# Kernel tuning notes

Measured on AMD Instinct MI355X. Metric: run time of the kernel, lower is better.

The kernel has to match this reference:

```python
"""Hybrid chunk-causal streaming-encoder block (Hymba-style parallel head groups).

One trunk layer (DEPTH = 1), over all SEQ positions at once:
  mod  = SiLU(c) @ W_ada + b_ada -> adaLN (shift, scale, gate) for the mixer and the FFN sub-layer
  h    = RMSNorm(x) * (1 + scale) + shift
  P    = h @ W_in  (single combined input projection; columns partitioned as
         [conv B | conv C | conv h | MLA q-latent | MLA kv-latent | MLA rotary key])
  conv group : B * causal_depthwise_conv3(C * h_conv)           (D_MODEL/2 channels, 8 groups)
  MLA group  : multi-head latent attention, low-rank q and kv, decoupled rotary key,
               block-causal chunk mask (CHUNK = 64), swept in 128-query blocks
  x    = x + gate * W_out(concat(groupRMS(conv), groupRMS(MLA)))
  h2   = RMSNorm(x) * (1 + scale2) + shift2
  x    = x + gate2 * PEER(h2)   (product-key retrieval over 128^2 single-neuron experts)
  y    = RMSNorm(x)

Inputs: x (BATCH, SEQ, D_MODEL) f32, c (BATCH, D_MODEL) f32, per-layer weights with leading DEPTH axis.
Output: (BATCH, SEQ, D_MODEL).
"""
import jax, jax.numpy as jnp
from jax import lax
import numpy as np

D_MODEL = 2048
BATCH = 4
SEQ = 2048
DEPTH = 1

CHUNK = 64
Q_BLOCK = 128
D_CONV = D_MODEL // 2
CONV_GROUPS = 8
CONV_K = 3
QK_NOPE = 128
QK_ROPE = 64
V_HEAD = 128
MLA_HEADS = (D_MODEL // 2) // V_HEAD
D_ATTN_OUT = MLA_HEADS * V_HEAD
Q_LORA = D_MODEL // 4
KV_LORA = D_MODEL // 4
ROPE_THETA = 10000.0
D_MIX = D_CONV + D_ATTN_OUT
IN_SPLIT_SIZES = (D_CONV, D_CONV, D_CONV, Q_LORA, KV_LORA, QK_ROPE)
IN_COLS = sum(IN_SPLIT_SIZES)
PEER_HEADS = 8
PEER_N_KEYS = 128
PEER_N_EXPERTS = PEER_N_KEYS * PEER_N_KEYS
PEER_QDIM = 256
PEER_TOPK = 16
PEER_TOKEN_BLOCK = 128
N_MOD = 6
EPS = 1e-6
NEG_INF = -1e30


def rms_norm(x, g):
    x32 = x.astype(jnp.float32)
    y = x32 * lax.rsqrt(jnp.mean(x32 * x32, axis=-1, keepdims=True) + EPS)
    return (y * g.astype(jnp.float32)).astype(x.dtype)


def group_rms_norm(x, g, n_groups):
    shp = x.shape
    xg = x.reshape(shp[:-1] + (n_groups, shp[-1] // n_groups)).astype(jnp.float32)
    y = xg * lax.rsqrt(jnp.mean(xg * xg, axis=-1, keepdims=True) + EPS)
    return (y.reshape(shp) * g.astype(jnp.float32)).astype(x.dtype)


def rope_tables(seq, dim):
    inv = 1.0 / (ROPE_THETA ** (jnp.arange(0, dim, 2, dtype=jnp.float32) / dim))
    ang = jnp.arange(seq, dtype=jnp.float32)[:, None] * inv[None, :]
    return jnp.cos(ang), jnp.sin(ang)


def apply_rope(x, cos, sin):
    x32 = x.astype(jnp.float32)
    x1, x2 = jnp.split(x32, 2, axis=-1)
    out = jnp.concatenate([x1 * cos - x2 * sin, x2 * cos + x1 * sin], axis=-1)
    return out.astype(x.dtype)


def short_conv_mixer(b_gate, c_gate, h, conv_w):
    z = c_gate * h
    seq = z.shape[1]
    zp = jnp.pad(z, ((0, 0), (CONV_K - 1, 0), (0, 0)))
    y = conv_w[0] * zp[:, 0:seq]
    for k in range(1, CONV_K):
        y = y + conv_w[k] * zp[:, k:k + seq]
    return b_gate * y


def mla_attention(q_lat, kv_lat, k_rope_raw, g_q_lat, w_uq, g_kv_lat, w_ukv):
    bsz, seq, _ = q_lat.shape
    q = (rms_norm(q_lat, g_q_lat) @ w_uq).reshape(bsz, seq, MLA_HEADS, QK_NOPE + QK_ROPE)
    q_nope, q_rope = q[..., :QK_NOPE], q[..., QK_NOPE:]
    kv = (rms_norm(kv_lat, g_kv_lat) @ w_ukv).reshape(bsz, seq, MLA_HEADS, QK_NOPE + V_HEAD)
    k_nope, v = kv[..., :QK_NOPE], kv[..., QK_NOPE:]
    cos, sin = rope_tables(seq, QK_ROPE)
    q_rope = apply_rope(q_rope, cos[None, :, None, :], sin[None, :, None, :])
    k_rope = apply_rope(k_rope_raw, cos[None], sin[None])
    scale = (QK_NOPE + QK_ROPE) ** -0.5
    chunk_id = jnp.arange(seq) // CHUNK
    outs = []
    for blk in range(seq // Q_BLOCK):
        q0, q1 = blk * Q_BLOCK, (blk + 1) * Q_BLOCK
        s = (jnp.einsum('bqhd,bkhd->bhqk', q_nope[:, q0:q1], k_nope[:, :q1])
             + jnp.einsum('bqhr,bkr->bhqk', q_rope[:, q0:q1], k_rope[:, :q1])).astype(jnp.float32) * scale
        mask = chunk_id[None, :q1] <= chunk_id[q0:q1, None]
        s = jnp.where(mask, s, NEG_INF)
        p = jax.nn.softmax(s, axis=-1).astype(v.dtype)
        outs.append(jnp.einsum('bhqk,bkhd->bqhd', p, v[:, :q1]))
    o = jnp.concatenate(outs, axis=1)
    return o.reshape(bsz, seq, D_ATTN_OUT)


def peer_ffn(h, w_q, sub_keys, u_tab, v_tab):
    bsz, seq, d = h.shape
    q = (h @ w_q).reshape(bsz, seq, PEER_HEADS, 2, PEER_QDIM // 2)
    scores = jnp.einsum('bshpd,hpnd->bshpn', q, sub_keys).astype(jnp.float32)
    top_v, top_i = lax.top_k(scores, PEER_TOPK)
    cand = top_v[..., 0, :, None] + top_v[..., 1, None, :]
    cand = cand.reshape(bsz, seq, PEER_HEADS, PEER_TOPK * PEER_TOPK)
    best_v, best_i = lax.top_k(cand, PEER_TOPK)
    i1 = jnp.take_along_axis(top_i[..., 0, :], best_i // PEER_TOPK, axis=-1)
    i2 = jnp.take_along_axis(top_i[..., 1, :], best_i % PEER_TOPK, axis=-1)
    expert = i1 * PEER_N_KEYS + i2
    gate = jax.nn.softmax(best_v, axis=-1).astype(h.dtype)
    n_sel = PEER_HEADS * PEER_TOPK
    n_blk = (bsz * seq) // PEER_TOKEN_BLOCK
    hb = h.reshape(n_blk, PEER_TOKEN_BLOCK, d)
    eb = expert.reshape(n_blk, PEER_TOKEN_BLOCK, n_sel)
    gb = gate.reshape(n_blk, PEER_TOKEN_BLOCK, n_sel)

    def token_block(args):
        hx, ids, g = args
        u = u_tab[ids]
        a = jnp.einsum('td,tnd->tn', hx, u)
        act = jax.nn.gelu(a, approximate=False) * g
        return jnp.einsum('tn,tnd->td', act, v_tab[ids])

    out = lax.map(token_block, (hb, eb, gb))
    return out.reshape(bsz, seq, d)


def setup_inputs(seed: int = 0) -> dict:
    key = jax.random.key(seed)
    ks = jax.random.split(key, 20)
    f32 = jnp.float32
    nrm = lambda k, shape, s: jax.random.normal(k, shape, f32) * s
    gain = lambda k, shape: 1.0 + 0.02 * jax.random.normal(k, shape, f32)
    L = DEPTH
    return {
        'x': jax.random.normal(ks[0], (BATCH, SEQ, D_MODEL), f32),
        'c': jax.random.normal(ks[1], (BATCH, D_MODEL), f32),
        'w_ada': nrm(ks[2], (L, D_MODEL, N_MOD * D_MODEL), 0.5 * D_MODEL ** -0.5),
        'b_ada': nrm(ks[3], (L, N_MOD * D_MODEL), 0.02),
        'g_norm_mix': gain(ks[4], (L, D_MODEL)),
        'w_in': nrm(ks[5], (L, D_MODEL, IN_COLS), D_MODEL ** -0.5),
        'conv_w': nrm(ks[6], (L, CONV_K, D_CONV), CONV_K ** -0.5),
        'g_q_lat': gain(ks[7], (L, Q_LORA)),
        'w_uq': nrm(ks[8], (L, Q_LORA, MLA_HEADS * (QK_NOPE + QK_ROPE)), Q_LORA ** -0.5),
        'g_kv_lat': gain(ks[9], (L, KV_LORA)),
        'w_ukv': nrm(ks[10], (L, KV_LORA, MLA_HEADS * (QK_NOPE + V_HEAD)), KV_LORA ** -0.5),
        'g_out_conv': gain(ks[11], (L, D_CONV)),
        'g_out_attn': gain(ks[12], (L, D_ATTN_OUT)),
        'w_out': nrm(ks[13], (L, D_MIX, D_MODEL), D_MIX ** -0.5),
        'g_norm_ffn': gain(ks[14], (L, D_MODEL)),
        'peer_w_q': nrm(ks[15], (L, D_MODEL, PEER_HEADS * PEER_QDIM), D_MODEL ** -0.5),
        'peer_sub_keys': nrm(ks[16], (L, PEER_HEADS, 2, PEER_N_KEYS, PEER_QDIM // 2), (PEER_QDIM // 2) ** -0.5),
        'peer_u': nrm(ks[17], (L, PEER_N_EXPERTS, D_MODEL), D_MODEL ** -0.5),
        'peer_v': nrm(ks[18], (L, PEER_N_EXPERTS, D_MODEL), PEER_HEADS ** -0.5),
        'g_final': gain(ks[19], (D_MODEL,)),
    }


def reference(x, c, w_ada, b_ada, g_norm_mix, w_in, conv_w, g_q_lat, w_uq, g_kv_lat, w_ukv,
              g_out_conv, g_out_attn, w_out, g_norm_ffn, peer_w_q, peer_sub_keys, peer_u, peer_v, g_final):
    split_at = np.cumsum(IN_SPLIT_SIZES)[:-1].tolist()
    c_act = jax.nn.silu(c)
    for l in range(DEPTH):
        mod = c_act @ w_ada[l] + b_ada[l]
        sh_m, sc_m, gt_m, sh_f, sc_f, gt_f = [m[:, None, :] for m in jnp.split(mod, N_MOD, axis=-1)]
        h = rms_norm(x, g_norm_mix[l]) * (1 + sc_m) + sh_m
        proj = h @ w_in[l]
        b_g, c_g, h_c, q_lat, kv_lat, k_rope_raw = jnp.split(proj, split_at, axis=-1)
        conv_out = short_conv_mixer(b_g, c_g, h_c, conv_w[l])
        attn_out = mla_attention(q_lat, kv_lat, k_rope_raw, g_q_lat[l], w_uq[l],
                                 g_kv_lat[l], w_ukv[l])
        merged = jnp.concatenate([group_rms_norm(conv_out, g_out_conv[l], CONV_GROUPS),
                                  group_rms_norm(attn_out, g_out_attn[l], MLA_HEADS)], axis=-1)
        x = x + gt_m * (merged @ w_out[l])
        h2 = rms_norm(x, g_norm_ffn[l]) * (1 + sc_f) + sh_f
        x = x + gt_f * peer_ffn(h2, peer_w_q[l], peer_sub_keys[l], peer_u[l], peer_v[l])
    return rms_norm(x, g_final)
```

## Files before the change

kernel.hip:

```cpp
#include <hip/hip_runtime.h>
#include <cstdio>
#include <cstdint>

#ifndef N_LAUNCH_PER_PHASE
#define N_LAUNCH_PER_PHASE 0
#endif

#define DI __device__ __forceinline__
typedef unsigned short u16;
typedef __attribute__((ext_vector_type(8))) short bf16x8;
typedef __attribute__((ext_vector_type(16))) float f32x16;
typedef __attribute__((ext_vector_type(2))) __bf16 bf2_t;
typedef __attribute__((ext_vector_type(2))) float f2_t;
typedef __attribute__((ext_vector_type(4))) unsigned u32x4;
typedef __attribute__((ext_vector_type(2))) unsigned u32x2;
#define MFMA(a, b, c) __builtin_amdgcn_mfma_f32_32x32x16_bf16((a), (b), (c), 0, 0, 0)

constexpr int T_ = 8192, D_ = 2048, S_ = 2048;
constexpr int INC = 4160;
constexpr float EPS = 1e-6f;
constexpr int NPH = 13;

constexpr size_t al256(size_t x) { return (x + 255) & ~(size_t)255; }
constexpr size_t WS_BAR = 0;
constexpr size_t WS_MOD = 32768;
constexpr size_t WS_ROPE = WS_MOD + al256(4 * 12288 * 4);
constexpr size_t WS_WINT = WS_ROPE + al256(2048 * 32 * 8);
constexpr size_t WS_WUQT = WS_WINT + al256((size_t)4224 * 2048 * 2);
constexpr size_t WS_WUKVT = WS_WUQT + al256((size_t)1536 * 512 * 2);
constexpr size_t WS_WOUTT = WS_WUKVT + al256((size_t)2048 * 512 * 2);
constexpr size_t WS_WQT = WS_WOUTT + al256((size_t)2048 * 2048 * 2);
constexpr size_t WS_SK = WS_WQT + al256((size_t)2048 * 2048 * 2);
constexpr size_t WS_U = WS_SK + al256((size_t)262144 * 2);
constexpr size_t WS_V = WS_U + al256((size_t)16384 * 2048);
constexpr size_t WS_H = WS_V + al256((size_t)16384 * 2048);
constexpr size_t WS_P = WS_H + al256((size_t)T_ * D_ * 2);
constexpr size_t WS_Q = WS_P + al256((size_t)T_ * INC * 2);
constexpr size_t WS_K = WS_Q + al256((size_t)T_ * 1536 * 2);
constexpr size_t WS_VT = WS_K + al256((size_t)T_ * 1536 * 2);
constexpr size_t WS_MG = WS_VT + al256((size_t)T_ * 1024 * 2);
constexpr size_t WS_X1 = WS_MG + al256((size_t)T_ * D_ * 2);
constexpr size_t WS_IDS = WS_X1 + al256((size_t)T_ * D_ * 4);
constexpr size_t WS_GATE = WS_IDS + al256((size_t)T_ * 128 * 4);
constexpr size_t WS_USC = WS_GATE + al256((size_t)T_ * 128 * 4);
constexpr size_t WS_VSC = WS_USC + 65536;
constexpr size_t WS_MODP = WS_VSC + 65536;
constexpr size_t WS_ACT = WS_MODP + al256((size_t)4 * 4 * 12288 * 4);
constexpr size_t WS_H2Q = WS_ACT + al256((size_t)T_ * 128 * 4);
constexpr size_t WS_HSC = WS_H2Q + al256((size_t)T_ * D_);
constexpr size_t WS_END = WS_HSC + al256((size_t)T_ * 4);
constexpr size_t WS_PA = WS_MG;
constexpr size_t WS_OUTP = WS_Q;
static_assert(WS_VT + (size_t)T_ * 1024 * 2 - WS_Q >= (size_t)T_ * D_ * 4, "OUTP alias");
static_assert((size_t)8 * T_ * 128 * 4 <= (size_t)T_ * D_ * 2, "PA alias");

constexpr int LDS_BYTES = 16 + 2 * 2 * 128 * 72 * 2 + 512;

struct Params {
  const float* in[20];
  float* out;
  char* ws;
  int ph_lo, ph_hi, coop, pad;
};

DI unsigned pk2(float a, float b) { f2_t v = {a, b}; bf2_t r = __builtin_convertvector(v, bf2_t); return __builtin_bit_cast(unsigned, r); }
DI float bflo(unsigned u) { return __uint_as_float(u << 16); }
DI float bfhi(unsigned u) { return __uint_as_float(u & 0xffff0000u); }
DI float dot2(unsigned a, unsigned b, float c) { return __builtin_amdgcn_fdot2_f32_bf16(__builtin_bit_cast(bf2_t, a), __builtin_bit_cast(bf2_t, b), c, false); }
DI float wave_sum(float v) {
#pragma unroll
  for (int o = 32; o >= 1; o >>= 1) v += __shfl_xor(v, o);
  return v;
}

#define XB_TMO      128
#define XB_XCNT(j)  (256  + 64 * (j))
#define XB_XSUB(j)  (1280 + 64 * (j))
#define XB_XGEN(j)  (2304 + 64 * (j))
#define XB_TOP      3328
#define XB_TOPGEN   3392
#define XCD_BAR_WORDS 3456
#define XB_SPIN_CAP (1u << 22)
#define LAS __attribute__((address_space(3)))
DI unsigned xb_ld(unsigned* p) { return __hip_atomic_load(p, __ATOMIC_RELAXED, __HIP_MEMORY_SCOPE_AGENT); }
DI unsigned xb_add(unsigned* p, unsigned v) { return __hip_atomic_fetch_add(p, v, __ATOMIC_RELAXED, __HIP_MEMORY_SCOPE_AGENT); }
DI unsigned xb_xcc_id() { return (unsigned)__builtin_amdgcn_s_getreg((3 << 11) | 20) & 0xFu; }
#define XB_SPIN(cond, bar) do { unsigned _sp = 0; while (cond) { __builtin_amdgcn_s_sleep(1); \
    if ((++_sp & 255u) == 0u) { if (xb_ld(&(bar)[XB_TMO])) break; if (_sp > XB_SPIN_CAP) { atomicAdd(&(bar)[XB_TMO], 1u); break; } } } } while (0)
struct XcdBarrier { unsigned* bar; unsigned x; volatile LAS unsigned* st; };
DI XcdBarrier xcd_barrier_post(unsigned* bar, volatile LAS unsigned* st) {
  XcdBarrier b; b.bar = bar; b.x = xb_xcc_id(); b.st = st;
  if (threadIdx.x == 0) (void)xb_add(&bar[XB_XCNT(b.x)], 1u);
  return b;
}
DI void xcd_barrier_complete(unsigned* bar, unsigned x, unsigned& nloc, unsigned& nx) {
  const unsigned G = gridDim.x * gridDim.y * gridDim.z;
  unsigned sum, cnt, mine, sp = 0u;
  for (;;) {
    sum = 0u; cnt = 0u; mine = 0u;
#pragma unroll
    for (unsigned j = 0; j < 16; ++j) { const unsigned c = xb_ld(&bar[XB_XCNT(j)]); sum += c; cnt += (c > 0u) ? 1u : 0u; mine = (j == x) ? c : mine; }
    if (sum == G) break;
    __builtin_amdgcn_s_sleep(1);
    if ((++sp & 255u) == 0u) { if (xb_ld(&bar[XB_TMO])) break; if (sp > XB_SPIN_CAP) { atomicAdd(&bar[XB_TMO], 1u); break; } }
  }
  nloc = mine > 0u ? mine : 1u; nx = cnt > 0u ? cnt : 1u;
}
DI void xcd_barrier(const XcdBarrier& b) {
  asm volatile("s_waitcnt vmcnt(0)" ::: "memory");
  __syncthreads();
  if (threadIdx.x == 0) {
    unsigned* bar = b.bar;
    __builtin_amdgcn_s_waitcnt(0);
    unsigned nloc = b.st[0], nx = b.st[1];
    if (nloc == 0u) { xcd_barrier_complete(bar, b.x, nloc, nx); b.st[0] = nloc; b.st[1] = nx; }
    const unsigned old = xb_add(&bar[XB_XSUB(b.x)], 1u);
    const unsigned gen = old / nloc;
    if (old + 1u == (gen + 1u) * nloc) {
      __builtin_amdgcn_fence(__ATOMIC_RELEASE, "agent");
      asm volatile("s_waitcnt vmcnt(0)" ::: "memory");
      const unsigned og = xb_add(&bar[XB_TOP], 1u);
      const unsigned tg = og / nx;
      if (og + 1u == (tg + 1u) * nx) xb_add(&bar[XB_TOPGEN], 1u);
      else XB_SPIN(xb_ld(&bar[XB_TOPGEN]) == tg, bar);
      __builtin_amdgcn_fence(__ATOMIC_ACQUIRE, "agent");
      xb_add(&bar[XB_XGEN(b.x)], 1u);
      asm volatile("s_waitcnt vmcnt(0)" ::: "memory");
    } else {
      XB_SPIN(xb_ld(&bar[XB_XGEN(b.x)]) == gen, bar);
      __builtin_amdgcn_fence(__ATOMIC_ACQUIRE, "agent");
      asm volatile("s_waitcnt vmcnt(0)" ::: "memory");
    }
  }
  __syncthreads();
}

template <bool SWAP, class Epi>
DI void gemm_tile(const u16* __restrict__ A, int lda, const u16* __restrict__ Bt, int ldb, int K, int m0, int n0, char* smem, Epi&& epi) {
  u16* As = (u16*)(smem + 16);
  u16* Bs = As + 2 * 128 * 72;
  const int tid = threadIdx.x, lane = tid & 63, w = tid >> 6, wm = w >> 1, wn = w & 1;
  const int r = lane & 31, hi = lane >> 5;
  f32x16 acc[2][2];
#pragma unroll
  for (int a = 0; a < 2; ++a)
#pragma unroll
    for (int b = 0; b < 2; ++b)
#pragma unroll
      for (int i = 0; i < 16; ++i) acc[a][b][i] = 0.f;
  const int srow = tid >> 3, skc = tid & 7;
  const u16* ag = A + (size_t)(m0 + srow) * lda + skc * 8;
  const u16* bg = Bt + (size_t)(n0 + srow) * ldb + skc * 8;
  u32x4 ra[4], rb[4];
#pragma unroll
  for (int i = 0; i < 4; ++i) { ra[i] = *(const u32x4*)(ag + (size_t)i * 32 * lda); rb[i] = *(const u32x4*)(bg + (size_t)i * 32 * ldb); }
  __syncthreads();
#pragma unroll
  for (int i = 0; i < 4; ++i) { *(u32x4*)(As + (srow + 32 * i) * 72 + skc * 8) = ra[i]; *(u32x4*)(Bs + (srow + 32 * i) * 72 + skc * 8) = rb[i]; }
  __syncthreads();
  const int KT = K >> 6;
  for (int kt = 0; kt < KT; ++kt) {
    const int buf = kt & 1;
    if (kt + 1 < KT) {
      const int k0 = (kt + 1) << 6;
#pragma unroll
      for (int i = 0; i < 4; ++i) { ra[i] = *(const u32x4*)(ag + (size_t)i * 32 * lda + k0); rb[i] = *(const u32x4*)(bg + (size_t)i * 32 * ldb + k0); }
    }
    const u16* Asb = As + buf * 128 * 72 + (wm * 64 + r) * 72 + hi * 8;
    const u16* Bsb = Bs + buf * 128 * 72 + (wn * 64 + r) * 72 + hi * 8;
#pragma unroll
    for (int ks = 0; ks < 4; ++ks) {
      bf16x8 af[2], bfr[2];
      af[0] = *(const bf16x8*)(Asb + ks * 16);
      af[1] = *(const bf16x8*)(Asb + 32 * 72 + ks * 16);
      bfr[0] = *(const bf16x8*)(Bsb + ks * 16);
      bfr[1] = *(const bf16x8*)(Bsb + 32 * 72 + ks * 16);
#pragma unroll
      for (int mi = 0; mi < 2; ++mi)
#pragma unroll
        for (int ni = 0; ni < 2; ++ni) {
          if (SWAP) acc[mi][ni] = MFMA(bfr[ni], af[mi], acc[mi][ni]);
          else acc[mi][ni] = MFMA(af[mi], bfr[ni], acc[mi][ni]);
        }
    }
    if (kt + 1 < KT) {
      const int nb = buf ^ 1;
#pragma unroll
      for (int i = 0; i < 4; ++i) { *(u32x4*)(As + nb * 128 * 72 + (srow + 32 * i) * 72 + skc * 8) = ra[i]; *(u32x4*)(Bs + nb * 128 * 72 + (srow + 32 * i) * 72 + skc * 8) = rb[i]; }
    }
    __syncthreads();
  }
  epi(acc, m0 + wm * 64, n0 + wn * 64, r, hi);
}

DI void tile_rstd512(const u16* __restrict__ A, int lda, int m0, float* rs) {
  const int tid = threadIdx.x, row = tid >> 1, half = tid & 1;
  const uint4* p = (const uint4*)(A + (size_t)(m0 + row) * lda + half * 256);
  float ss = 0.f;
#pragma unroll 8
  for (int i = 0; i < 32; ++i) {
    uint4 v = p[i];
    ss = dot2(v.x, v.x, ss); ss = dot2(v.y, v.y, ss); ss = dot2(v.z, v.z, ss); ss = dot2(v.w, v.w, ss);
  }
// ... 89 lines not shown
  for (int j = 0; j < 2; ++j)
#pragma unroll
    for (int q = 0; q < 4; ++q) {
      const float4 t = *(const float4*)(sr + 1024 * j + q * 4);
      v[j * 4 + q] = t;
      amax = fmaxf(amax, fmaxf(fmaxf(fabsf(t.x), fabsf(t.y)), fmaxf(fabsf(t.z), fabsf(t.w))));
    }
  amax = wave_max(amax);
  const float sc = amax > 0.f ? 127.f / amax : 0.f;
  if (lane == 0) scales[row] = amax * (1.f / 127.f);
#pragma unroll
  for (int j = 0; j < 2; ++j) {
    unsigned d[4];
#pragma unroll
    for (int q = 0; q < 4; ++q) { const float4 t = v[j * 4 + q]; d[q] = pack_i8x4(t.x * sc, t.y * sc, t.z * sc, t.w * sc); }
    *(uint4*)(dst + (size_t)row * 2048 + 1024 * j + lane * 16) = make_uint4(d[0], d[1], d[2], d[3]);
  }
}

DI void mod_item(const Params& p, int item, char* smem) {
  float* cact = (float*)(smem + 16);
  float* red = cact + 4 * 512;
  const int t = threadIdx.x;
  const int cgi = item % 192, ksp = item / 192, kbase = ksp * 512;
  const float* c = p.in[1]; const float* W = p.in[2];
  float* mod = (float*)(p.ws + WS_MODP);
  __syncthreads();
  for (int i = t; i < 4 * 512; i += 256) { float v = c[(i >> 9) * 2048 + kbase + (i & 511)]; cact[i] = v / (1.f + __expf(-v)); }
  __syncthreads();
  const int cq = t & 15, kl = t >> 4, c0 = cgi * 64;
  float acc[4][4];
#pragma unroll
  for (int b = 0; b < 4; ++b)
#pragma unroll
    for (int j = 0; j < 4; ++j) acc[b][j] = 0.f;
  const float* wp = W + (size_t)(kbase + kl) * 12288 + c0 + cq * 4;
#pragma unroll 8
  for (int i = 0; i < 32; ++i) {
    const int k = kl + 16 * i;
    float4 w4 = *(const float4*)(wp + (size_t)i * 16 * 12288);
#pragma unroll
    for (int b = 0; b < 4; ++b) {
      const float a = cact[b * 512 + k];
      acc[b][0] += a * w4.x; acc[b][1] += a * w4.y; acc[b][2] += a * w4.z; acc[b][3] += a * w4.w;
    }
  }
#pragma unroll
  for (int b = 0; b < 4; ++b)
#pragma unroll
    for (int j = 0; j < 4; ++j) red[(kl * 16 + cq) * 17 + b * 4 + j] = acc[b][j];
  __syncthreads();
  {
    const int b = t >> 6, col = t & 63, q = col >> 2, j = col & 3;
    float s = 0.f;
#pragma unroll
    for (int k2 = 0; k2 < 16; ++k2) s += red[(k2 * 16 + q) * 17 + b * 4 + j];
    mod[(size_t)ksp * 49152 + b * 12288 + c0 + col] = s;
  }
}

constexpr int P0_MOD = 768;
constexpr int P0_TIN = 32 * 65, P0_TUQ = 8 * 24, P0_TUKV = 8 * 32, P0_TOUT = 32 * 32, P0_TWQ = 32 * 32;
constexpr int P0_SK = 32, P0_UV = 0, P0_ROPE = 32;
DI void phase0(const Params& p, char* smem) {
  constexpr int o1 = P0_MOD, o2 = o1 + P0_TIN, o3 = o2 + P0_TUQ, o4 = o3 + P0_TUKV, o5 = o4 + P0_TOUT, o6 = o5 + P0_TWQ, o7 = o6 + P0_SK, o8 = o7 + P0_UV, o9 = o8 + P0_UV, o10 = o9 + P0_ROPE;
  for (int it = blockIdx.x; it < o10; it += gridDim.x) {
    if (it < o1) mod_item(p, it, smem);
    else if (it < o2) { int j = it - o1; transpose_item(p.in[5], INC, 2048, nullptr, (u16*)(p.ws + WS_WINT), j / 65, j % 65, smem); }
    else if (it < o3) { int j = it - o2; transpose_item(p.in[8], 1536, 512, p.in[7], (u16*)(p.ws + WS_WUQT), j / 24, j % 24, smem); }
    else if (it < o4) { int j = it - o3; transpose_item(p.in[10], 2048, 512, p.in[9], (u16*)(p.ws + WS_WUKVT), j / 32, j % 32, smem); }
    else if (it < o5) { int j = it - o4; int tk = j / 32; transpose_item(p.in[13], 2048, 2048, tk < 16 ? p.in[11] : p.in[12] - 1024, (u16*)(p.ws + WS_WOUTT), tk, j % 32, smem); }
    else if (it < o6) { int j = it - o5; transpose_item(p.in[15], 2048, 2048, nullptr, (u16*)(p.ws + WS_WQT), j / 32, j % 32, smem); }
    else if (it < o7) convert_item(p.in[16], (u16*)(p.ws + WS_SK), (size_t)(it - o6) * 8192);
    else if (it < o8) fp8_rows_item(p.in[17], (unsigned char*)(p.ws + WS_U), (float*)(p.ws + WS_USC), it - o7);
    else if (it < o9) fp8_rows_item(p.in[18], (unsigned char*)(p.ws + WS_V), (float*)(p.ws + WS_VSC), it - o8);
    else {
      float2* rope = (float2*)(p.ws + WS_ROPE);
      const int base = (it - o9) * 2048;
      for (int e = threadIdx.x; e < 2048; e += 256) {
        const int idx = base + e, pos = idx >> 5, j = idx & 31;
        const float inv = 1.0f / powf(10000.0f, (float)(2 * j) / 64.0f);
        const float ang = (float)pos * inv;
        rope[idx] = make_float2(cosf(ang), sinf(ang));
      }
    }
  }
}

template <bool Q8>
DI void norm_rows(const float* __restrict__ X, const float* __restrict__ g, const float* mod, int bstride, u16* __restrict__ out, unsigned char* __restrict__ outq, float* __restrict__ qscale) {
  const int lane = threadIdx.x & 63, w = threadIdx.x >> 6;
  for (int row = blockIdx.x * 4 + w; row < T_; row += gridDim.x * 4) {
    const float* xr = X + (size_t)row * D_;
    float4 v[8];
    float ss = 0.f;
#pragma unroll
    for (int j = 0; j < 8; ++j) { v[j] = *(const float4*)(xr + j * 256 + lane * 4); ss += v[j].x * v[j].x + v[j].y * v[j].y + v[j].z * v[j].z + v[j].w * v[j].w; }
    ss = wave_sum(ss);
    const float rstd = rsqrtf(ss * (1.f / D_) + EPS);
    const int b = row >> 11;
    const float* sh = mod + b * bstride;
    const float* sc = sh + 2048;
    float amax = 0.f;
#pragma unroll
    for (int j = 0; j < 8; ++j) {
      const int d = j * 256 + lane * 4;
      const float4 gg = *(const float4*)(g + d), s4 = *(const float4*)(sc + d), h4 = *(const float4*)(sh + d);
      const float o0 = v[j].x * rstd * gg.x * (1.f + s4.x) + h4.x;
      const float o1 = v[j].y * rstd * gg.y * (1.f + s4.y) + h4.y;
      const float o2 = v[j].z * rstd * gg.z * (1.f + s4.z) + h4.z;
      const float o3 = v[j].w * rstd * gg.w * (1.f + s4.w) + h4.w;
      *(uint2*)(out + (size_t)row * D_ + d) = make_uint2(pk2(o0, o1), pk2(o2, o3));
      if (Q8) { v[j] = make_float4(o0, o1, o2, o3); amax = fmaxf(amax, fmaxf(fmaxf(fabsf(o0), fabsf(o1)), fmaxf(fabsf(o2), fabsf(o3)))); }
    }
    if (Q8) {
      amax = wave_max(amax);
      const float qs = amax > 0.f ? 127.f / amax : 0.f;
      if (lane == 0) qscale[row] = amax * (1.f / 127.f);
#pragma unroll
      for (int j = 0; j < 8; ++j) *(unsigned*)(outq + (size_t)row * D_ + j * 256 + lane * 4) = pack_i8x4(v[j].x * qs, v[j].y * qs, v[j].z * qs, v[j].w * qs);
    }
  }
}
DI void phase1(const Params& p, char* smem) {
  const float* mp = (const float*)(p.ws + WS_MODP); float* mod = (float*)(p.ws + WS_MOD); const float* bias = p.in[3];
  for (int i = blockIdx.x * 256 + threadIdx.x; i < 49152; i += gridDim.x * 256)
    mod[i] = ((mp[i] + mp[49152 + i]) + mp[2 * 49152 + i]) + mp[3 * 49152 + i] + bias[i % 12288];
  float* lm = (float*)(smem + 16);
  __syncthreads();
  for (int i = threadIdx.x; i < 4 * 4096; i += 256) {
    const int b = i >> 12, c = i & 4095, src = b * 12288 + c;
    lm[i] = ((mp[src] + mp[49152 + src]) + mp[2 * 49152 + src]) + mp[3 * 49152 + src] + bias[c];
  }
  __syncthreads();
  norm_rows<false>(p.in[0], p.in[4], lm, 4096, (u16*)(p.ws + WS_H), nullptr, nullptr);
}

constexpr int CTR_TILE = 3520, CTR_CHUNK = 3584;
DI int grab(unsigned* ctr, char* smem) {
  __syncthreads();
  if (threadIdx.x == 0) *(volatile unsigned*)(smem + 8) = atomicAdd(ctr, 1u);
  __syncthreads();
  return (int)*(volatile unsigned*)(smem + 8);
}
DI void uv_chunk(const Params& p, int c) {
#pragma unroll 1
  for (int i = 0; i < 4; ++i) {
    const int item = c * 4 + i;
    if (item < 4096) i8_rows_item(p.in[17], (unsigned char*)(p.ws + WS_U), (float*)(p.ws + WS_USC), item);
    else fp8_rows_item(p.in[18], (unsigned char*)(p.ws + WS_V), (float*)(p.ws + WS_VSC), item - 4096);
  }
}
DI void phase2(const Params& p, char* smem) {
  const u16* H = (const u16*)(p.ws + WS_H); const u16* W = (const u16*)(p.ws + WS_WINT); u16* P = (u16*)(p.ws + WS_P);
  unsigned* ctr = (unsigned*)(p.ws + WS_BAR);
  if (blockIdx.x & 1) {
#pragma unroll 1
    for (int q = 0; q < 4; ++q) { const int c = grab(ctr + CTR_CHUNK, smem); if (c < 2048) uv_chunk(p, c); }
  }
  for (;;) {
    const int it = grab(ctr + CTR_TILE, smem);
    if (it >= 64 * 33) break;
    const int tn = it / 64, tm = it % 64;
    gemm_tile<true>(H, D_, W, D_, D_, tm * 128, tn * 128, smem, [&](f32x16 (&acc)[2][2], int mb, int nb, int r, int hi) __attribute__((always_inline)) {
      if (nb >= INC) return;
#pragma unroll
      for (int mi = 0; mi < 2; ++mi)
#pragma unroll
        for (int ni = 0; ni < 2; ++ni)
#pragma unroll
          for (int g = 0; g < 4; ++g) {
            const int row = mb + mi * 32 + r, col = nb + ni * 32 + hi * 4 + 8 * g;
            *(uint2*)(P + (size_t)row * INC + col) = make_uint2(pk2(acc[mi][ni][4 * g], acc[mi][ni][4 * g + 1]), pk2(acc[mi][ni][4 * g + 2], acc[mi][ni][4 * g + 3]));
          }
    });
  }
  for (;;) {
    const int c = grab(ctr + CTR_CHUNK, smem);
    if (c >= 2048) break;
    uv_chunk(p, c);
  }
}

DI void phase3(const Params& p, char* smem) {
  const u16* P = (const u16*)(p.ws + WS_P);
  u16* Q = (u16*)(p.ws + WS_Q); u16* Kb = (u16*)(p.ws + WS_K); u16* VT = (u16*)(p.ws + WS_VT); u16* MG = (u16*)(p.ws + WS_MG);
  const float2* rope = (const float2*)(p.ws + WS_ROPE);
  float* rs = (float*)(smem + 16 + 2 * 2 * 128 * 72 * 2);
  constexpr int NQ = 64 * 12, NKV = 64 * 16, NKR = 1024, NCV = 1024;
  const float qscale = 0.07216878364870322f * 1.4426950408889634f;
  for (int it = blockIdx.x; it < NQ + NKV + NKR + NCV; it += gridDim.x) {
    if (it < NQ) {
      const int tn = it / 64, tm = it % 64;
      __syncthreads();
      tile_rstd512(P + 3072, INC, tm * 128, rs);
      gemm_tile<true>(P + 3072, INC, (const u16*)(p.ws + WS_WUQT), 512, 512, tm * 128, tn * 128, smem, [&](f32x16 (&acc)[2][2], int mb, int nb, int r, int hi) __attribute__((always_inline)) {
        const bool is_rope = ((nb >> 6) % 3) == 2;
#pragma unroll
        for (int mi = 0; mi < 2; ++mi) {
          const int row = mb + mi * 32 + r;
          const float sc = rs[row - tm * 128] * qscale;
          const int pos = row & (S_ - 1);
#pragma unroll
          for (int g = 0; g < 4; ++g) {
            const int j = hi * 4 + 8 * g;
            float a0[4], a1[4];
#pragma unroll
            for (int e = 0; e < 4; ++e) { a0[e] = acc[mi][0][4 * g + e] * sc; a1[e] = acc[mi][1][4 * g + e] * sc; }
            if (is_rope) {
#pragma unroll
              for (int e = 0; e < 4; ++e) {
                const float2 cs = rope[pos * 32 + j + e];
                const float x1 = a0[e], x2 = a1[e];
                a0[e] = x1 * cs.x - x2 * cs.y; a1[e] = x2 * cs.x + x1 * cs.y;
              }
            }
            *(uint2*)(Q + (size_t)row * 1536 + nb + j) = make_uint2(pk2(a0[0], a0[1]), pk2(a0[2], a0[3]));
            *(uint2*)(Q + (size_t)row * 1536 + nb + 32 + j) = make_uint2(pk2(a1[0], a1[1]), pk2(a1[2], a1[3]));
          }
        }
      });
    } else if (it < NQ + NKV) {
      const int j2 = it - NQ, tn = j2 / 64, tm = j2 % 64;
      __syncthreads();
      tile_rstd512(P + 3584, INC, tm * 128, rs);
      const int head = tn >> 1;
      if ((tn & 1) == 0) {
        gemm_tile<true>(P + 3584, INC, (const u16*)(p.ws + WS_WUKVT), 512, 512, tm * 128, tn * 128, smem, [&](f32x16 (&acc)[2][2], int mb, int nb, int r, int hi) __attribute__((always_inline)) {
#pragma unroll
          for (int mi = 0; mi < 2; ++mi) {
            const int row = mb + mi * 32 + r;
            const float sc = rs[row - tm * 128];
#pragma unroll
            for (int ni = 0; ni < 2; ++ni)
#pragma unroll
              for (int g = 0; g < 4; ++g) {
                const int d = (nb & 127) + ni * 32 + hi * 4 + 8 * g;
                *(uint2*)(Kb + (size_t)row * 1536 + head * 192 + d) = make_uint2(pk2(acc[mi][ni][4 * g] * sc, acc[mi][ni][4 * g + 1] * sc), pk2(acc[mi][ni][4 * g + 2] * sc, acc[mi][ni][4 * g + 3] * sc));
              }
          }
        });
      } else {
        gemm_tile<false>(P + 3584, INC, (const u16*)(p.ws + WS_WUKVT), 512, 512, tm * 128, tn * 128, smem, [&](f32x16 (&acc)[2][2], int mb, int nb, int r, int hi) __attribute__((always_inline)) {
#pragma unroll
          for (int mi = 0; mi < 2; ++mi)
#pragma unroll
            for (int g = 0; g < 4; ++g) {
              const int row0 = mb + mi * 32 + hi * 4 + 8 * g;
              const float s0 = rs[row0 - tm * 128], s1 = rs[row0 + 1 - tm * 128], s2 = rs[row0 + 2 - tm * 128], s3 = rs[row0 + 3 - tm * 128];
              const int b = row0 >> 11, t = row0 & (S_ - 1);
#pragma unroll
              for (int ni = 0; ni < 2; ++ni) {
                const int d = (nb & 127) + ni * 32 + r;
                *(uint2*)(VT + ((size_t)((b * 8 + head) * 128 + d)) * S_ + t) = make_uint2(pk2(acc[mi][ni][4 * g] * s0, acc[mi][ni][4 * g + 1] * s1), pk2(acc[mi][ni][4 * g + 2] * s2, acc[mi][ni][4 * g + 3] * s3));
              }
            }
        });
      }
    } else if (it < NQ + NKV + NKR) {
      const int j2 = it - NQ - NKV;
      const int row = j2 * 8 + (threadIdx.x >> 5), j = threadIdx.x & 31, pos = row & (S_ - 1);
      const float x1 = bflo((unsigned)P[(size_t)row * INC + 4096 + j]), x2 = bflo((unsigned)P[(size_t)row * INC + 4096 + 32 + j]);
      const float2 cs = rope[pos * 32 + j];
      const float o1 = x1 * cs.x - x2 * cs.y, o2 = x2 * cs.x + x1 * cs.y;
      const u16 b1 = (u16)(pk2(o1, 0.f) & 0xffffu), b2 = (u16)(pk2(o2, 0.f) & 0xffffu);
#pragma unroll
      for (int h = 0; h < 8; ++h) { Kb[(size_t)row * 1536 + h * 192 + 128 + j] = b1; Kb[(size_t)row * 1536 + h * 192 + 160 + j] = b2; }
    } else {
      const int j2 = it - NQ - NKV - NKR;
      const int wi = j2 * 4 + (threadIdx.x >> 6), lane = threadIdx.x & 63;
      const int g = wi & 7, run = wi >> 3;
      const int row0 = run * 16, t0 = row0 & (S_ - 1);
      const int ch = g * 128 + lane * 2;
      const float* cw = p.in[6];
      const float w00 = cw[ch], w01 = cw[ch + 1], w10 = cw[1024 + ch], w11 = cw[1024 + ch + 1], w20 = cw[2048 + ch], w21 = cw[2048 + ch + 1];
      float zm1a = 0.f, zm1b = 0.f, zm2a = 0.f, zm2b = 0.f;
      if (t0 > 0) {
        const unsigned c1 = *(const unsigned*)(P + (size_t)(row0 - 1) * INC + 1024 + ch), h1 = *(const unsigned*)(P + (size_t)(row0 - 1) * INC + 2048 + ch);
        const unsigned c2 = *(const unsigned*)(P + (size_t)(row0 - 2) * INC + 1024 + ch), h2 = *(const unsigned*)(P + (size_t)(row0 - 2) * INC + 2048 + ch);
        zm1a = bflo(c1) * bflo(h1); zm1b = bfhi(c1) * bfhi(h1); zm2a = bflo(c2) * bflo(h2); zm2b = bfhi(c2) * bfhi(h2);
      }
#pragma unroll 4
      for (int tt = 0; tt < 16; ++tt) {
        const size_t ro = (size_t)(row0 + tt) * INC;
        const unsigned bb = *(const unsigned*)(P + ro + ch), cc = *(const unsigned*)(P + ro + 1024 + ch), hh = *(const unsigned*)(P + ro + 2048 + ch);
        const float za = bflo(cc) * bflo(hh), zb = bfhi(cc) * bfhi(hh);
        const float ya = bflo(bb) * (w00 * zm2a + w10 * zm1a + w20 * za), yb = bfhi(bb) * (w01 * zm2b + w11 * zm1b + w21 * zb);
        zm2a = zm1a; zm2b = zm1b; zm1a = za; zm1b = zb;
        const float ss = wave_sum(ya * ya + yb * yb);
        const float rstd = rsqrtf(ss * (1.f / 128.f) + EPS);
        *(unsigned*)(MG + (size_t)(row0 + tt) * D_ + ch) = pk2(ya * rstd, yb * rstd);
      }
    }
  }
}

DI void phase4(const Params& p, char* smem) {
  const u16* Q = (const u16*)(p.ws + WS_Q); const u16* Kb = (const u16*)(p.ws + WS_K); const u16* VT = (const u16*)(p.ws + WS_VT);
  u16* MG = (u16*)(p.ws + WS_MG);
  u16* Ks = (u16*)(smem + 16);
  u16* Vs = Ks + 64 * 200;
  float* mrg = (float*)(smem + 16);
  const int tid = threadIdx.x, lane = tid & 63, w = tid >> 6, qh = w & 1, kh = w >> 1, r = lane & 31, hi = lane >> 5;
  for (int it = blockIdx.x; it < 512; it += gridDim.x) {
    const int pi = it & 15, h = (it >> 4) & 7, b = it >> 7;
    for (int sub = 0; sub < 2; ++sub) {
      const int c = sub ? (31 - pi) : pi;
      const size_t qrow = (size_t)b * S_ + c * 64 + qh * 32 + r;
      bf16x8 qf[12];
#pragma unroll
      for (int ks = 0; ks < 12; ++ks) qf[ks] = *(const bf16x8*)(Q + qrow * 1536 + h * 192 + ks * 16 + hi * 8);
      f32x16 O[4];
#pragma unroll
      for (int dt = 0; dt < 4; ++dt)
#pragma unroll
        for (int i = 0; i < 16; ++i) O[dt][i] = 0.f;
      float m = -1e30f, l = 0.f;
      u32x4 kr[6]; u32x4 vr[4];
      const u16* kg = Kb + ((size_t)b * S_ + (tid >> 2)) * 1536 + h * 192 + (tid & 3) * 8;
      const u16* vg = VT + ((size_t)((b * 8 + h) * 128 + (tid >> 1))) * S_ + (tid & 1) * 8;
      u16* ksw = Ks + (tid >> 2) * 200 + (tid & 3) * 8;
      u16* vsw = Vs + (tid >> 1) * 68 + (tid & 1) * 8;
      auto load_tile = [&]() __attribute__((always_inline)) {
#pragma unroll
        for (int i = 0; i < 6; ++i) kr[i] = *(const u32x4*)(kg + i * 32);
#pragma unroll
        for (int i = 0; i < 4; ++i) vr[i] = *(const u32x4*)(vg + i * 16);
        kg += 64 * 1536; vg += 64;
      };
      load_tile();
      for (int kt = 0; kt <= c; ++kt) {
        __syncthreads();
#pragma unroll
        for (int i = 0; i < 6; ++i) *(u32x4*)(ksw + i * 32) = kr[i];
#pragma unroll
        for (int i = 0; i < 4; ++i) { u32x2 lo2 = {vr[i][0], vr[i][1]}, hi2 = {vr[i][2], vr[i][3]}; *(u32x2*)(vsw + i * 16) = lo2; *(u32x2*)(vsw + i * 16 + 4) = hi2; }
        __syncthreads();
        if (kt < c) load_tile();
        f32x16 s;
#pragma unroll
        for (int i = 0; i < 16; ++i) s[i] = 0.f;
        const u16* kp = Ks + (kh * 32 + r) * 200 + hi * 8;
#pragma unroll
        for (int ks = 0; ks < 12; ++ks) { bf16x8 kf = *(const bf16x8*)(kp + ks * 16); s = MFMA(kf, qf[ks], s); }
        float mx = s[0];
#pragma unroll
        for (int i = 1; i < 16; ++i) mx = fmaxf(mx, s[i]);
        mx = fmaxf(mx, __shfl_xor(mx, 32));
        const float mn = fmaxf(m, mx);
        const float alpha = exp2f(m - mn);
        m = mn;
        float rsum = 0.f;
#pragma unroll
        for (int i = 0; i < 16; ++i) { s[i] = exp2f(s[i] - mn); rsum += s[i]; }
        l = l * alpha + rsum;
#pragma unroll
        for (int dt = 0; dt < 4; ++dt)
#pragma unroll
          for (int i = 0; i < 16; ++i) O[dt][i] *= alpha;
#pragma unroll
        for (int st = 0; st < 2; ++st) {
          uint4 pu = make_uint4(pk2(s[8 * st], s[8 * st + 1]), pk2(s[8 * st + 2], s[8 * st + 3]), pk2(s[8 * st + 4], s[8 * st + 5]), pk2(s[8 * st + 6], s[8 * st + 7]));
          const bf16x8 pf = __builtin_bit_cast(bf16x8, pu);
#pragma unroll
          for (int dt = 0; dt < 4; ++dt) {
            const u16* vp = Vs + (dt * 32 + r) * 68 + kh * 32 + 16 * st + 4 * hi;
            uint2 v0 = *(const uint2*)vp, v1 = *(const uint2*)(vp + 8);
            const bf16x8 vf = __builtin_bit_cast(bf16x8, make_uint4(v0.x, v0.y, v1.x, v1.y));
            O[dt] = MFMA(vf, pf, O[dt]);
          }
        }
      }
      l += __shfl_xor(l, 32);
      __syncthreads();
      float* mq = mrg + qh * 66 * 64;
      if (kh == 1) {
#pragma unroll
        for (int dt = 0; dt < 4; ++dt)
#pragma unroll
          for (int i = 0; i < 16; ++i) mq[(dt * 16 + i) * 64 + lane] = O[dt][i];
        mq[64 * 64 + lane] = m; mq[65 * 64 + lane] = l;
      }
      __syncthreads();
      if (kh == 0) {
        const float m1 = mq[64 * 64 + lane], l1 = mq[65 * 64 + lane];
        const float mt = fmaxf(m, m1), a0 = exp2f(m - mt), a1 = exp2f(m1 - mt);
        const float inv = 1.f / (l * a0 + l1 * a1);
        float ss = 0.f;
#pragma unroll
        for (int dt = 0; dt < 4; ++dt)
#pragma unroll
          for (int i = 0; i < 16; ++i) { const float o = (O[dt][i] * a0 + mq[(dt * 16 + i) * 64 + lane] * a1) * inv; O[dt][i] = o; ss += o * o; }
        ss += __shfl_xor(ss, 32);
        const float rstd = rsqrtf(ss * (1.f / 128.f) + EPS);
#pragma unroll
        for (int dt = 0; dt < 4; ++dt)
#pragma unroll
          for (int g = 0; g < 4; ++g) {
            const int d = dt * 32 + hi * 4 + 8 * g;
            *(uint2*)(MG + qrow * D_ + 1024 + h * 128 + d) = make_uint2(pk2(O[dt][4 * g] * rstd, O[dt][4 * g + 1] * rstd), pk2(O[dt][4 * g + 2] * rstd, O[dt][4 * g + 3] * rstd));
          }
      }
    }
  }
}

DI void phase5(const Params& p, char* smem) {
  const u16* MG = (const u16*)(p.ws + WS_MG); const u16* W = (const u16*)(p.ws + WS_WOUTT);
  const float* X = p.in[0]; const float* mod = (const float*)(p.ws + WS_MOD); float* X1 = (float*)(p.ws + WS_X1);
  for (int it = blockIdx.x; it < 64 * 16; it += gridDim.x) {
    const int tn = it / 64, tm = it % 64;
    gemm_tile<true>(MG, D_, W, D_, D_, tm * 128, tn * 128, smem, [&](f32x16 (&acc)[2][2], int mb, int nb, int r, int hi) __attribute__((always_inline)) {
#pragma unroll
      for (int mi = 0; mi < 2; ++mi) {
        const int row = mb + mi * 32 + r, b = row >> 11;
        const float* gt = mod + b * 12288 + 2 * 2048;
#pragma unroll
        for (int ni = 0; ni < 2; ++ni)
#pragma unroll
          for (int g = 0; g < 4; ++g) {
            const int col = nb + ni * 32 + hi * 4 + 8 * g;
            const float4 xv = *(const float4*)(X + (size_t)row * D_ + col), gv = *(const float4*)(gt + col);
            float4 o;
            o.x = xv.x + gv.x * acc[mi][ni][4 * g]; o.y = xv.y + gv.y * acc[mi][ni][4 * g + 1]; o.z = xv.z + gv.z * acc[mi][ni][4 * g + 2]; o.w = xv.w + gv.w * acc[mi][ni][4 * g + 3];
            *(float4*)(X1 + (size_t)row * D_ + col) = o;
          }
      }
    });
  }
}

DI void phase7(const Params& p, char* smem) {
  const u16* H2 = (const u16*)(p.ws + WS_H); const u16* W = (const u16*)(p.ws + WS_WQT); u16* PQ = (u16*)(p.ws + WS_P);
  for (int it = blockIdx.x; it < 64 * 16; it += gridDim.x) {
    const int tn = it / 64, tm = it % 64;
    gemm_tile<true>(H2, D_, W, D_, D_, tm * 128, tn * 128, smem, [&](f32x16 (&acc)[2][2], int mb, int nb, int r, int hi) __attribute__((always_inline)) {
#pragma unroll
      for (int mi = 0; mi < 2; ++mi)
#pragma unroll
        for (int ni = 0; ni < 2; ++ni)
#pragma unroll
          for (int g = 0; g < 4; ++g) {
            const int row = mb + mi * 32 + r, col = nb + ni * 32 + hi * 4 + 8 * g;
            *(uint2*)(PQ + (size_t)row * D_ + col) = make_uint2(pk2(acc[mi][ni][4 * g], acc[mi][ni][4 * g + 1]), pk2(acc[mi][ni][4 * g + 2], acc[mi][ni][4 * g + 3]));
          }
    });
  }
}

DI unsigned f2ord(float v) { unsigned u = __float_as_uint(v); return u ^ ((unsigned)((int)u >> 31) | 0x80000000u); }
#define TOPK_INSERT(keys, x) { _Pragma("unroll") for (int _j = 0; _j < 16; ++_j) { const unsigned _h = max(keys[_j], x); x = min(keys[_j], x); keys[_j] = _h; } }
DI void phase8(const Params& p, char* smem) {
  const u16* PQ = (const u16*)(p.ws + WS_P); const u16* SK = (const u16*)(p.ws + WS_SK);
  int* IDS = (int*)(p.ws + WS_IDS); float* GATE = (float*)(p.ws + WS_GATE);
  float* sc = (float*)(smem + 16);
  const int tid = threadIdx.x, lane = tid & 63, w = tid >> 6, r = lane & 31, hi = lane >> 5;
  for (int it = blockIdx.x; it < 128 * 8; it += gridDim.x) {
    const int h = it & 7, tile = it >> 3;
    const int pp = w >> 1, rh = w & 1;
    __syncthreads();
    {
      f32x16 acc[4];
#pragma unroll
      for (int nt = 0; nt < 4; ++nt)
#pragma unroll
        for (int i = 0; i < 16; ++i) acc[nt][i] = 0.f;
      const u16* ap = PQ + (size_t)(tile * 64 + rh * 32 + r) * D_ + h * 256 + pp * 128 + hi * 8;
      const u16* bp = SK + ((size_t)(h * 2 + pp) * 128 + r) * 128 + hi * 8;
#pragma unroll
      for (int ks = 0; ks < 8; ++ks) {
        const bf16x8 af = *(const bf16x8*)(ap + ks * 16);
#pragma unroll
        for (int nt = 0; nt < 4; ++nt) { const bf16x8 bf = *(const bf16x8*)(bp + nt * 32 * 128 + ks * 16); acc[nt] = MFMA(af, bf, acc[nt]); }
      }
#pragma unroll
      for (int nt = 0; nt < 4; ++nt)
#pragma unroll
        for (int i = 0; i < 16; ++i) sc[(pp * 64 + rh * 32 + hi * 4 + (i & 3) + 8 * (i >> 2)) * 129 + nt * 32 + r] = acc[nt][i];
    }
    __syncthreads();
    if (tid < 128) {
      float* row = sc + tid * 129;
      unsigned keys[16];
#pragma unroll
      for (int j = 0; j < 16; ++j) keys[j] = 0u;
#pragma unroll 4
      for (int n = 0; n < 128; ++n) {
        unsigned x = (f2ord(row[n]) & 0xFFFFFF80u) | (unsigned)(127 - n);
        TOPK_INSERT(keys, x);
      }
      float vals[16];
#pragma unroll
      for (int j = 0; j < 16; ++j) vals[j] = row[127 - (keys[j] & 127u)];
#pragma unroll
      for (int j = 0; j < 16; ++j) { row[j] = vals[j]; row[16 + j] = __int_as_float((int)(127 - (keys[j] & 127u))); }
    }
    __syncthreads();
    if (tid < 64) {
      const float* ra = sc + tid * 129; const float* rb = sc + (64 + tid) * 129;
      float a[16], bq[16];
#pragma unroll
      for (int j = 0; j < 16; ++j) { a[j] = ra[j]; bq[j] = rb[j]; }
      unsigned keys[16];
#pragma unroll
      for (int j = 0; j < 16; ++j) keys[j] = 0u;
#pragma unroll
      for (int i = 0; i < 16; ++i)
#pragma unroll
        for (int j = 0; j < 16; ++j)
          if ((i + 1) * (j + 1) <= 16) {
            unsigned x = (f2ord(a[i] + bq[j]) & 0xFFFFFF00u) | (unsigned)(255 - (i * 16 + j));
            TOPK_INSERT(keys, x);
// ... 249 lines not shown
```

Measured before the change: 1.271 ms.

## Fuse latent RMS sum-of-squares into projection epilogue; skip unneeded softmax rescales

The input-projection GEMM epilogue now writes per-row partial sums of squares for the q and kv latent columns to a new workspace buffer. The later up-projection tiles read these partials instead of re-reading 512 latent columns per row to compute the RMS scale. The attention inner loop uses the raw hardware exp2 builtin and skips rescaling the output accumulators when no lane's running max increased. Costs are an extra small buffer and store traffic in the epilogue, and the partial sums come from fp32 accumulators rather than the bf16-rounded values, which changes numerics slightly.

```diff
diff --git a/kernel.hip b/kernel.hip
--- a/kernel.hip
+++ b/kernel.hip
@@ -48,7 +48,8 @@
 constexpr size_t WS_ACT = WS_MODP + al256((size_t)4 * 4 * 12288 * 4);
 constexpr size_t WS_H2Q = WS_ACT + al256((size_t)T_ * 128 * 4);
 constexpr size_t WS_HSC = WS_H2Q + al256((size_t)T_ * D_);
-constexpr size_t WS_END = WS_HSC + al256((size_t)T_ * 4);
+constexpr size_t WS_SSQ = WS_HSC + al256((size_t)T_ * 4);
+constexpr size_t WS_END = WS_SSQ + al256((size_t)T_ * 16 * 4);
 constexpr size_t WS_PA = WS_MG;
 constexpr size_t WS_OUTP = WS_Q;
 static_assert(WS_VT + (size_t)T_ * 1024 * 2 - WS_Q >= (size_t)T_ * D_ * 4, "OUTP alias");
@@ -444,7 +445,7 @@
   }
 }
 DI void phase2(const Params& p, char* smem) {
-  const u16* H = (const u16*)(p.ws + WS_H); const u16* W = (const u16*)(p.ws + WS_WINT); u16* P = (u16*)(p.ws + WS_P);
+  const u16* H = (const u16*)(p.ws + WS_H); const u16* W = (const u16*)(p.ws + WS_WINT); u16* P = (u16*)(p.ws + WS_P); float* SSQ = (float*)(p.ws + WS_SSQ);
   unsigned* ctr = (unsigned*)(p.ws + WS_BAR);
   if (blockIdx.x & 1) {
 #pragma unroll 1
@@ -465,6 +466,18 @@
             const int row = mb + mi * 32 + r, col = nb + ni * 32 + hi * 4 + 8 * g;
             *(uint2*)(P + (size_t)row * INC + col) = make_uint2(pk2(acc[mi][ni][4 * g], acc[mi][ni][4 * g + 1]), pk2(acc[mi][ni][4 * g + 2], acc[mi][ni][4 * g + 3]));
           }
+      if (nb >= 3072 && nb < 4096) {
+#pragma unroll
+        for (int mi = 0; mi < 2; ++mi) {
+          float ss = 0.f;
+#pragma unroll
+          for (int ni = 0; ni < 2; ++ni)
+#pragma unroll
+            for (int i = 0; i < 16; ++i) ss += acc[mi][ni][i] * acc[mi][ni][i];
+          ss += __shfl_xor(ss, 32);
+          if (hi == 0) SSQ[(size_t)(mb + mi * 32 + r) * 16 + ((nb - 3072) >> 6)] = ss;
+        }
+      }
     });
   }
   for (;;) {
@@ -477,7 +490,7 @@
 DI void phase3(const Params& p, char* smem) {
   const u16* P = (const u16*)(p.ws + WS_P);
   u16* Q = (u16*)(p.ws + WS_Q); u16* Kb = (u16*)(p.ws + WS_K); u16* VT = (u16*)(p.ws + WS_VT); u16* MG = (u16*)(p.ws + WS_MG);
-  const float2* rope = (const float2*)(p.ws + WS_ROPE);
+  const float2* rope = (const float2*)(p.ws + WS_ROPE); const float* SSQ = (const float*)(p.ws + WS_SSQ);
   float* rs = (float*)(smem + 16 + 2 * 2 * 128 * 72 * 2);
   constexpr int NQ = 64 * 12, NKV = 64 * 16, NKR = 1024, NCV = 1024;
   const float qscale = 0.07216878364870322f * 1.4426950408889634f;
@@ -485,7 +498,7 @@
     if (it < NQ) {
       const int tn = it / 64, tm = it % 64;
       __syncthreads();
-      tile_rstd512(P + 3072, INC, tm * 128, rs);
+      if (threadIdx.x < 128) { const float4* sp = (const float4*)(SSQ + (size_t)(tm * 128 + threadIdx.x) * 16); const float4 a = sp[0], b = sp[1]; rs[threadIdx.x] = rsqrtf((((a.x + a.y) + (a.z + a.w)) + ((b.x + b.y) + (b.z + b.w))) * (1.f / 512.f) + EPS); }
       gemm_tile<true>(P + 3072, INC, (const u16*)(p.ws + WS_WUQT), 512, 512, tm * 128, tn * 128, smem, [&](f32x16 (&acc)[2][2], int mb, int nb, int r, int hi) __attribute__((always_inline)) {
         const bool is_rope = ((nb >> 6) % 3) == 2;
 #pragma unroll
@@ -515,7 +528,7 @@
     } else if (it < NQ + NKV) {
       const int j2 = it - NQ, tn = j2 / 64, tm = j2 % 64;
       __syncthreads();
-      tile_rstd512(P + 3584, INC, tm * 128, rs);
+      if (threadIdx.x < 128) { const float4* sp = (const float4*)(SSQ + (size_t)(tm * 128 + threadIdx.x) * 16 + 8); const float4 a = sp[0], b = sp[1]; rs[threadIdx.x] = rsqrtf((((a.x + a.y) + (a.z + a.w)) + ((b.x + b.y) + (b.z + b.w))) * (1.f / 512.f) + EPS); }
       const int head = tn >> 1;
       if ((tn & 1) == 0) {
         gemm_tile<true>(P + 3584, INC, (const u16*)(p.ws + WS_WUKVT), 512, 512, tm * 128, tn * 128, smem, [&](f32x16 (&acc)[2][2], int mb, int nb, int r, int hi) __attribute__((always_inline)) {
@@ -640,16 +653,19 @@
         for (int i = 1; i < 16; ++i) mx = fmaxf(mx, s[i]);
         mx = fmaxf(mx, __shfl_xor(mx, 32));
         const float mn = fmaxf(m, mx);
-        const float alpha = exp2f(m - mn);
+        const float alpha = __builtin_amdgcn_exp2f(m - mn);
+        const bool resc = __builtin_amdgcn_ballot_w64(mn > m) != 0ull;
         m = mn;
         float rsum = 0.f;
 #pragma unroll
-        for (int i = 0; i < 16; ++i) { s[i] = exp2f(s[i] - mn); rsum += s[i]; }
+        for (int i = 0; i < 16; ++i) { s[i] = __builtin_amdgcn_exp2f(s[i] - mn); rsum += s[i]; }
         l = l * alpha + rsum;
-#pragma unroll
-        for (int dt = 0; dt < 4; ++dt)
-#pragma unroll
-          for (int i = 0; i < 16; ++i) O[dt][i] *= alpha;
+        if (resc) {
+#pragma unroll
+          for (int dt = 0; dt < 4; ++dt)
+#pragma unroll
+            for (int i = 0; i < 16; ++i) O[dt][i] *= alpha;
+        }
 #pragma unroll
         for (int st = 0; st < 2; ++st) {
           uint4 pu = make_uint4(pk2(s[8 * st], s[8 * st + 1]), pk2(s[8 * st + 2], s[8 * st + 3]), pk2(s[8 * st + 4], s[8 * st + 5]), pk2(s[8 * st + 6], s[8 * st + 7]));
```

New measurement: 1.244 ms. 1.02x faster.
